# Performance work log

Hardware: AMD Instinct MI355X
Metric: run time of the kernel (lower is better)

## Reference

```python
"""Four post-norm (DeepNorm) layers of a chunk-causal hybrid streaming encoder trunk.

Each layer: x -> LN(alpha*x + W_o[ sig(g_a)*up_a(HGRN2(x)) + sig(g_b)*up_b(S5(x)) ])
            x -> LN(alpha*x + PEER(x))
Input  x: (BATCH, SEQ, D_MODEL) float32.
Output  : (BATCH, SEQ, D_MODEL).
"""
import math
import jax, jax.numpy as jnp
from jax import lax
import numpy as np

D_MODEL = 2048
BATCH = 1
SEQ = 8192
DEPTH = 4

CHUNK = 64
A_HEADS = 8
A_KDIM = 128
A_VDIM = 128
A_KWIDTH = A_HEADS * A_KDIM
A_VWIDTH = A_HEADS * A_VDIM
B_GROUPS = 64
B_GROUP_CH = 16
B_STATE = 64
B_WIDTH = B_GROUPS * B_GROUP_CH
S5_DT_MIN = 1e-3
S5_DT_MAX = 1e-1
S5_EIG_CLIP = -1e-4
IN_SIZES = (A_KWIDTH, A_KWIDTH, A_VWIDTH, A_VWIDTH, B_WIDTH, D_MODEL, D_MODEL)
IN_COLS = sum(IN_SIZES)
IN_SPLITS = tuple(int(v) for v in np.cumsum(IN_SIZES)[:-1])
P_HEADS = 8
P_QDIM = 256
P_HALF = P_QDIM // 2
P_NKEYS = 128
P_NEXP = P_NKEYS * P_NKEYS
P_TOPK = 16
P_BLOCK = 128
ALPHA = (2.0 * DEPTH) ** 0.25
BETA = (8.0 * DEPTH) ** -0.25
LN_EPS = 1e-5
RMS_EPS = 1e-6


def layer_norm(x, g, b):
    xf = x.astype(jnp.float32)
    mu = jnp.mean(xf, axis=-1, keepdims=True)
    var = jnp.mean(jnp.square(xf - mu), axis=-1, keepdims=True)
    y = (xf - mu) * lax.rsqrt(var + LN_EPS) * g.astype(jnp.float32) + b.astype(jnp.float32)
    return y.astype(x.dtype)


def hgrn2_lower_bounds(lb_logits):
    p = jax.nn.softmax(lb_logits.astype(jnp.float32), axis=0)
    c = jnp.cumsum(p, axis=0)
    return c - c[0:1]


def hgrn2_mixer(q, fz, i, g, lb, norm_g):
    bsz, L, _ = q.shape
    nc = L // CHUNK
    f32 = jnp.float32
    q = q.astype(f32); fz = fz.astype(f32); i = i.astype(f32)
    logf = jnp.logaddexp(jnp.log(lb), jnp.log1p(-lb) + jax.nn.log_sigmoid(fz))
    k = -jnp.expm1(logf)

    def to_chunks(t, d):
        return jnp.moveaxis(t.reshape(bsz, nc, CHUNK, A_HEADS, d), 1, 0)

    qc = to_chunks(q, A_KDIM)
    kc = to_chunks(k, A_KDIM)
    vc = to_chunks(i, A_VDIM)
    bc = jnp.cumsum(to_chunks(logf, A_KDIM), axis=2)
    mask = jnp.tril(jnp.ones((CHUNK, CHUNK), dtype=bool))[None, :, :, None, None]

    def step(S, inp):
        qq, kk, vv, bb = inp
        b_last = bb[:, -1]
        o_inter = jnp.einsum('bthd,bhdv->bthv', qq * jnp.exp(bb), S)
        diff = bb[:, :, None] - bb[:, None, :]
        decay = jnp.exp(jnp.where(mask, diff, -jnp.inf))
        att = jnp.sum(qq[:, :, None] * kk[:, None, :] * decay, axis=-1)
        o_intra = jnp.einsum('btsh,bshv->bthv', att, vv)
        k_tail = kk * jnp.exp(b_last[:, None] - bb)
        S = jnp.exp(b_last)[..., None] * S + jnp.einsum('bshd,bshv->bhdv', k_tail, vv)
        return S, o_inter + o_intra

    S0 = jnp.zeros((bsz, A_HEADS, A_KDIM, A_VDIM), f32)
    _, o = lax.scan(step, S0, (qc, kc, vc, bc))
    o = jnp.moveaxis(o, 0, 1).reshape(bsz, L, A_HEADS, A_VDIM)
    o = o * lax.rsqrt(jnp.mean(jnp.square(o), axis=-1, keepdims=True) + RMS_EPS)
    o = o * norm_g.astype(f32).reshape(A_HEADS, A_VDIM)
    o = o.reshape(bsz, L, A_VWIDTH) * jax.nn.sigmoid(g.astype(f32))
    return o


def _complex_affine_combine(e1, e2):
    a1r, a1i, b1r, b1i = e1
    a2r, a2i, b2r, b2i = e2
    ar = a2r * a1r - a2i * a1i
    ai = a2r * a1i + a2i * a1r
    br = a2r * b1r - a2i * b1i + b2r
    bi = a2r * b1i + a2i * b1r + b2i
    return ar, ai, br, bi


def s5_mixer(u, lam_re, lam_im, log_step, b_re, b_im, c_re, c_im, d, w_glu):
    bsz, L, _ = u.shape
    f32 = jnp.float32
    uf = u.astype(f32).reshape(bsz, L, B_GROUPS, B_GROUP_CH)
    lr = jnp.minimum(lam_re.astype(f32), S5_EIG_CLIP)
    li = lam_im.astype(f32)
    dt = jnp.exp(log_step.astype(f32))[:, None]
    mag = jnp.exp(lr * dt)
    ar = mag * jnp.cos(li * dt)
    ai = mag * jnp.sin(li * dt)
    den = lr * lr + li * li
    nr = ar - 1.0
    zr = (nr * lr + ai * li) / den
    zi = (ai * lr - nr * li) / den
    br_, bi_ = b_re.astype(f32), b_im.astype(f32)
    bbr = zr[..., None] * br_ - zi[..., None] * bi_
    bbi = zr[..., None] * bi_ + zi[..., None] * br_
    bur = jnp.einsum('blgn,gpn->blgp', uf, bbr)
    bui = jnp.einsum('blgn,gpn->blgp', uf, bbi)
    a_r = jnp.broadcast_to(ar, bur.shape)
    a_i = jnp.broadcast_to(ai, bui.shape)
    _, _, xr, xi = lax.associative_scan(_complex_affine_combine, (a_r, a_i, bur, bui), axis=1)
    y = (jnp.einsum('blgp,gnp->blgn', xr, c_re.astype(f32))
         - jnp.einsum('blgp,gnp->blgn', xi, c_im.astype(f32))
         + d.astype(f32) * uf)
    y = jax.nn.gelu(y).reshape(bsz, L, B_WIDTH)
    h = y @ w_glu.astype(f32)
    return h[..., :B_WIDTH] * jax.nn.sigmoid(h[..., B_WIDTH:])


def peer_ffn(x, w_q, keys, u_tab, v_tab):
    bsz, L, _ = x.shape
    f32 = jnp.float32
    q = (x @ w_q).astype(f32).reshape(bsz, L, P_HEADS, P_QDIM)
    kf = keys.astype(f32)
    s1 = jnp.einsum('blhd,hnd->blhn', q[..., :P_HALF], kf[:, 0])
    s2 = jnp.einsum('blhd,hnd->blhn', q[..., P_HALF:], kf[:, 1])
    v1, i1 = lax.top_k(s1, P_TOPK)
    v2, i2 = lax.top_k(s2, P_TOPK)
    cand = (v1[..., :, None] + v2[..., None, :]).reshape(bsz, L, P_HEADS, P_TOPK * P_TOPK)
    cid = (i1[..., :, None] * P_NKEYS + i2[..., None, :]).reshape(bsz, L, P_HEADS, P_TOPK * P_TOPK)
    vals, pos = lax.top_k(cand, P_TOPK)
    eid = jnp.take_along_axis(cid, pos, axis=-1)
    gate = jax.nn.softmax(vals, axis=-1).astype(x.dtype)
    nb = L // P_BLOCK

    def blocks(t):
        return jnp.moveaxis(t.reshape((bsz, nb, P_BLOCK) + t.shape[2:]), 1, 0)

    def block_fn(args):
        xb, eb, gb = args
        ue = jnp.take(u_tab, eb, axis=0)
        ve = jnp.take(v_tab, eb, axis=0)
        act = jax.nn.gelu(jnp.einsum('btd,bthkd->bthk', xb, ue)) * gb
        return jnp.einsum('bthk,bthkd->btd', act, ve).astype(x.dtype)

    y = lax.map(block_fn, (blocks(x), blocks(eid), blocks(gate)))
    return jnp.moveaxis(y, 0, 1).reshape(bsz, L, D_MODEL)


def setup_inputs(seed: int = 0) -> dict:
    key = jax.random.key(seed)
    ks = jax.random.split(key, 24)
    f32 = jnp.float32
    nrm = lambda k, s, sc: jax.random.normal(k, s, f32) * sc
    n_idx = jnp.arange(B_STATE, dtype=f32) * math.pi
    return {
        'x': nrm(ks[0], (BATCH, SEQ, D_MODEL), 1.0),
        'w_in': nrm(ks[1], (DEPTH, D_MODEL, IN_COLS), D_MODEL ** -0.5),
        'hgrn_lb_logits': nrm(ks[2], (DEPTH, A_KWIDTH), 0.1),
        'hgrn_norm_g': 1.0 + nrm(ks[3], (DEPTH, A_VWIDTH), 0.02),
        's5_lambda_re': -0.5 + nrm(ks[4], (DEPTH, B_GROUPS, B_STATE), 0.01),
        's5_lambda_im': n_idx + nrm(ks[5], (DEPTH, B_GROUPS, B_STATE), 0.01),
        's5_log_step': jax.random.uniform(ks[6], (DEPTH, B_GROUPS), f32, math.log(S5_DT_MIN), math.log(S5_DT_MAX)),
        's5_b_re': nrm(ks[7], (DEPTH, B_GROUPS, B_STATE, B_GROUP_CH), (2.0 * B_GROUP_CH) ** -0.5),
        's5_b_im': nrm(ks[8], (DEPTH, B_GROUPS, B_STATE, B_GROUP_CH), (2.0 * B_GROUP_CH) ** -0.5),
        's5_c_re': nrm(ks[9], (DEPTH, B_GROUPS, B_GROUP_CH, B_STATE), (2.0 * B_STATE) ** -0.5),
        's5_c_im': nrm(ks[10], (DEPTH, B_GROUPS, B_GROUP_CH, B_STATE), (2.0 * B_STATE) ** -0.5),
        's5_d': nrm(ks[11], (DEPTH, B_GROUPS, B_GROUP_CH), 1.0),
        's5_w_glu': nrm(ks[12], (DEPTH, B_WIDTH, 2 * B_WIDTH), B_WIDTH ** -0.5),
        'w_up_a': nrm(ks[13], (DEPTH, A_VWIDTH, D_MODEL), BETA * A_VWIDTH ** -0.5),
        'w_up_b': nrm(ks[14], (DEPTH, B_WIDTH, D_MODEL), BETA * B_WIDTH ** -0.5),
        'w_o': nrm(ks[15], (DEPTH, D_MODEL, D_MODEL), BETA * D_MODEL ** -0.5),
        'ln1_g': 1.0 + nrm(ks[16], (DEPTH, D_MODEL), 0.02),
        'ln1_b': nrm(ks[17], (DEPTH, D_MODEL), 0.02),
        'peer_w_q': nrm(ks[18], (DEPTH, D_MODEL, P_HEADS * P_QDIM), D_MODEL ** -0.5),
        'peer_keys': nrm(ks[19], (DEPTH, P_HEADS, 2, P_NKEYS, P_HALF), P_HALF ** -0.5),
        'peer_u': nrm(ks[20], (DEPTH, P_NEXP, D_MODEL), D_MODEL ** -0.5),
        'peer_v': nrm(ks[21], (DEPTH, P_NEXP, D_MODEL), BETA * D_MODEL ** -0.5),
        'ln2_g': 1.0 + nrm(ks[22], (DEPTH, D_MODEL), 0.02),
        'ln2_b': nrm(ks[23], (DEPTH, D_MODEL), 0.02),
    }


def reference(x, w_in, hgrn_lb_logits, hgrn_norm_g, s5_lambda_re, s5_lambda_im, s5_log_step,
              s5_b_re, s5_b_im, s5_c_re, s5_c_im, s5_d, s5_w_glu, w_up_a, w_up_b, w_o,
              ln1_g, ln1_b, peer_w_q, peer_keys, peer_u, peer_v, ln2_g, ln2_b):
    lbs = hgrn2_lower_bounds(hgrn_lb_logits)
    for l in range(DEPTH):
        proj = x @ w_in[l]
        qa, fa, ia, ga, ub, gate_a, gate_b = jnp.split(proj, IN_SPLITS, axis=-1)
        oa = hgrn2_mixer(qa, fa, ia, ga, lbs[l], hgrn_norm_g[l]).astype(x.dtype)
        ob = s5_mixer(ub, s5_lambda_re[l], s5_lambda_im[l], s5_log_step[l], s5_b_re[l], s5_b_im[l],
                      s5_c_re[l], s5_c_im[l], s5_d[l], s5_w_glu[l]).astype(x.dtype)
        merged = (jax.nn.sigmoid(gate_a) * (oa @ w_up_a[l])
                  + jax.nn.sigmoid(gate_b) * (ob @ w_up_b[l]))
        x = layer_norm(ALPHA * x + merged @ w_o[l], ln1_g[l], ln1_b[l])
        y = peer_ffn(x, peer_w_q[l], peer_keys[l], peer_u[l], peer_v[l])
        x = layer_norm(ALPHA * x + y, ln2_g[l], ln2_b[l])
    return x
```

## Files before the change

### kernel.hip

```cpp
#include <hip/hip_runtime.h>
#include <cstdio>
#include <cstdint>

#define LAS __attribute__((address_space(3)))
#define GAS __attribute__((address_space(1)))
typedef unsigned short bf16;
typedef unsigned v4u __attribute__((ext_vector_type(4)));
typedef unsigned v2u __attribute__((ext_vector_type(2)));
typedef float f32x4 __attribute__((ext_vector_type(4)));
typedef float f32x2 __attribute__((ext_vector_type(2)));
typedef short bf16x8 __attribute__((ext_vector_type(8)));
typedef short s16x4 __attribute__((ext_vector_type(4)));

#ifndef ONE_LAUNCH
#define ONE_LAUNCH 1
#endif

constexpr int T = 8192, D = 2048, DEPTH = 4, NIN = 9216;
constexpr int AW = 1024;
constexpr int NCH = 128;
constexpr float ALPHA = 1.6817928305074290f;
constexpr float LN_EPS = 1e-5f, RMS_EPS = 1e-6f;
constexpr int NEXP = 16384;
constexpr int LP = 160;
// ... 30 lines not shown
constexpr size_t WS_BL   = WS_SP + 32 * MiB;
constexpr size_t WS_XLOC = WS_BL + 1 * MiB;
constexpr size_t WS_XS   = WS_XLOC + 4 * MiB;
constexpr size_t WS_OAB  = WS_XS + 4 * MiB;
constexpr size_t WS_YB   = WS_OAB + 32 * MiB;
constexpr size_t WS_MG   = WS_YB + 16 * MiB;
constexpr size_t WS_R    = WS_MG + 32 * MiB;
constexpr size_t WS_SC   = WS_R + 64 * MiB;
constexpr size_t WS_TBU  = WS_SC + 64 * MiB;
constexpr size_t WS_TBV  = WS_TBU + 256 * MiB;
constexpr size_t WS_SEID = WS_TBV + 256 * MiB;
constexpr size_t WS_SGATE= WS_SEID + 6 * MiB;
constexpr size_t WS_PACK = WS_SGATE + 4 * MiB;
constexpr size_t WS_START= WS_PACK + 6 * MiB;
constexpr size_t WS_PACK2= WS_START + 1 * MiB;
constexpr size_t WS_XBS  = WS_PACK2 + 13 * MiB;
constexpr size_t WS_END  = WS_XBS + 32 * MiB;
constexpr size_t WS_XH = WS_XBS;
constexpr size_t WS_XQ = WS_X1;
constexpr size_t WS_SX = WS_X1 + 16 * MiB;
constexpr size_t WS_SU = WS_X1 + 17 * MiB;
constexpr size_t WS_SW = WS_X1 + 18 * MiB;
constexpr size_t WS_WP8 = WS_WQB;
constexpr size_t WS_RH = WS_R;

constexpr int CW_TMO = 0, CW_CODE = 1;
constexpr int CW_BAR = 4096;

constexpr int RING_BYTES = 131072;
constexpr int LDSCTL_OFF = RING_BYTES, MISC_OFF = LDSCTL_OFF + 320;
constexpr int LDS_BYTES = 147456;

#define LDS_WAIT() asm volatile("s_waitcnt lgkmcnt(0)" ::: "memory")
#define VM_WAIT() asm volatile("s_waitcnt vmcnt(0)" ::: "memory")
__device__ __forceinline__ unsigned cvt_pk_bf16(float lo, float hi) { unsigned r; asm volatile("v_cvt_pk_bf16_f32 %0, %1, %2" : "=v"(r) : "v"(lo), "v"(hi)); return r; }
typedef _Float16 h2_t __attribute__((ext_vector_type(2)));
__device__ __forceinline__ unsigned cvt_pk_f16a(float lo, float hi) { unsigned r; asm volatile("v_cvt_pk_f16_f32 %0, %1, %2" : "=v"(r) : "v"(lo), "v"(hi)); return r; }
__device__ __forceinline__ unsigned cvt_pk_f16(float lo, float hi) { h2_t p; p.x = (_Float16)lo; p.y = (_Float16)hi; return __builtin_bit_cast(unsigned, p); }
__device__ __forceinline__ float dot2h(unsigned a, unsigned b, float c) { return __builtin_amdgcn_fdot2(__builtin_bit_cast(h2_t, a), __builtin_bit_cast(h2_t, b), c, false); }
__device__ __forceinline__ unsigned pkfmah(unsigned a, unsigned b, unsigned c) { return __builtin_bit_cast(unsigned, __builtin_elementwise_fma(__builtin_bit_cast(h2_t, a), __builtin_bit_cast(h2_t, b), __builtin_bit_cast(h2_t, c))); }
__device__ __forceinline__ float bf_lo(unsigned u) { return __uint_as_float(u << 16); }
__device__ __forceinline__ float bf_hi(unsigned u) { return __uint_as_float(u & 0xffff0000u); }
__device__ __forceinline__ float bf2f(bf16 b) { return __uint_as_float(((unsigned)b) << 16); }
__device__ __forceinline__ bf16 f2bf(float f) { return (bf16)(cvt_pk_bf16(f, 0.f) & 0xffffu); }
__device__ __forceinline__ float fexp(float x) { return __builtin_amdgcn_exp2f(x * 1.4426950408889634f); }
__device__ __forceinline__ float flog(float x) { return __builtin_amdgcn_logf(x) * 0.6931471805599453f; }
// ... 24 lines not shown
__host__ __device__ __forceinline__ void stage_rc(int b, int& R, int& C) { const int st = b / 1024, sb = b % 1024, swz = sb ^ (((sb >> 9) & 1) << 5); R = (st >> 1) * 16 + swz / 64; C = (st & 1) * 32 + (swz % 64) / 2; }
__host__ __device__ __forceinline__ int perm32(int rho) { const int n = rho >> 4, i = rho & 15; return 8 * (i >> 2) + 4 * n + (i & 3); }

struct Unit { int pm, pn; };
struct Gemm { const bf16_t* A; const bf16_t* Bt; int M, N, K, lda, ldb, bkoff; long blstride; };

struct StaticOrder {
    int nM, nN, nwg, G, c;
    __host__ __device__ void init(int M, int N, int G_, int c_) { nM = M / BM; nN = N / BM; nwg = nM * nN; G = G_; c = c_; }
    __host__ __device__ bool next(int i, Unit& u) const {
        const long L = (long)i * G + c; if (L >= nwg) return false;
        int wgid = (int)L; { const int q = nwg / NXCD, r = nwg % NXCD, xcd = wgid % NXCD, off = wgid / NXCD; wgid = (xcd < r ? xcd * (q + 1) : r * (q + 1) + (xcd - r) * q) + off; }
        const int nig = WGM * nN, gid = wgid / nig, fm = gid * WGM, gsz = (nM - fm) < WGM ? (nM - fm) : WGM;
        u.pm = fm + ((wgid % nig) % gsz); u.pn = (wgid % nig) / gsz; return true;
    }
    __device__ __forceinline__ void a_ready(const Unit&) const {}
    __device__ __forceinline__ void done(const Unit&) const {}
};

struct OffOrder {
    StaticOrder b; int pn0;
    __device__ void init(int M, int N, int G_, int c_, int pn0_) { b.init(M, N, G_, c_); pn0 = pn0_; }
    __device__ bool next(int i, Unit& u) const { if (!b.next(i, u)) return false; u.pn += pn0; return true; }
    __device__ __forceinline__ void a_ready(const Unit&) const {}
    __device__ __forceinline__ void done(const Unit&) const {}
};
struct PairOrder {
    int c, c0, nN, nwg;
    __device__ bool next(int i, Unit& u) const { if (c < c0 || i >= 2) return false; const int id = (c - c0) * 2 + i; if (id >= nwg) return false; u.pm = id / nN; u.pn = id % nN; return true; }
    __device__ __forceinline__ void a_ready(const Unit&) const {}
    __device__ __forceinline__ void done(const Unit&) const {}
};
typedef f32x4 Acc[2][2][4][2];

typedef _Float16 f16x8 __attribute__((ext_vector_type(8)));
typedef int i32x4 __attribute__((ext_vector_type(4)));
template <class Epi, class Sched, bool ALIGN_EPI = false, bool F16 = false, bool ASL = false, bool I8 = false>
__device__ __forceinline__ void gemm_phase(PG8_LAS unsigned char* lds, const Gemm g, const Sched& S, const Epi& E, int wv) {
    int tid_ = wv * 64 + lane_id(); asm volatile("" : "+v"(tid_));
    const int tid = tid_, wid = __builtin_amdgcn_readfirstlane(tid >> 6), lane = tid & 63, wr = wid >> 2, wc = wid & 3, fr = lane & 15, fq = lane >> 4;
    const int K = g.K, nt = K / BK;
    unsigned voffA[2], voffB[2];
#pragma unroll
    for (int i = 0; i < 2; ++i) { int R, C; stage_rc(tid * 16 + i * 8192, R, C); const int Rb = Epi::PERM ? ((R & ~31) + perm32(R & 31)) : R;
        voffA[i] = ASL ? (unsigned)(((C >> 5) * g.lda + R) * 64 + (C & 31) * 2) : (unsigned)(R * g.lda + C) * 2u; voffB[i] = (unsigned)(Rb * g.ldb + C) * 2u; }
    const size_t kstep = (size_t)(BK * 2), kstepA = ASL ? (size_t)g.lda * 128 : (size_t)(BK * 2);
// ... 106 lines not shown
                    const h2_t x0 = __builtin_bit_cast(h2_t, a0), x1 = __builtin_bit_cast(h2_t, a1), x2 = __builtin_bit_cast(h2_t, a2), x3 = __builtin_bit_cast(h2_t, a3);
                    v4u w; w.x = cvt_pk_f16a(v0[0] + ALPHA * (float)x0.x, v0[1] + ALPHA * (float)x0.y); w.y = cvt_pk_f16a(v0[2] + ALPHA * (float)x1.x, v0[3] + ALPHA * (float)x1.y);
                    w.z = cvt_pk_f16a(v1[0] + ALPHA * (float)x2.x, v1[1] + ALPHA * (float)x2.y); w.w = cvt_pk_f16a(v1[2] + ALPHA * (float)x3.x, v1[3] + ALPHA * (float)x3.y);
                    *(v4u*)(RS + eo) = w; } }
        }
    }
};
struct EpiF16 {
    static constexpr bool PERM = true, HAS_MID = false;
    bf16_t* O; int ldc;
    __device__ __forceinline__ void operator()(const Acc& acc, const Unit& u, int wr, int wc, int fr, int fq) const {
        vlaunder(fr, fq);
        const int row0 = u.pm * BM + wr * 64 + fr, col0 = u.pn * BM + wc * 32 + 8 * fq;
#pragma unroll
        for (int ai = 0; ai < 2; ++ai)
#pragma unroll
            for (int m = 0; m < 4; ++m) { bf16_t* rowp = O + (size_t)(row0 + ai * HALF + m * 16) * ldc + col0;
#pragma unroll
                for (int bj = 0; bj < 2; ++bj) { const f32x4 v0 = acc[ai][bj][m][0], v1 = acc[ai][bj][m][1];
                    v4u w; w.x = cvt_pk_f16a(v0[0], v0[1]); w.y = cvt_pk_f16a(v0[2], v0[3]); w.z = cvt_pk_f16a(v1[0], v1[1]); w.w = cvt_pk_f16a(v1[2], v1[3]);
                    *(v4u*)(rowp + bj * HALF) = w; } }
    }
};
struct EpiSc8 {
    static constexpr bool PERM = true, HAS_MID = false;
    bf16_t* O; const float* SXp; const float* SWp;
    __device__ __forceinline__ void operator()(const Acc& acc, const Unit& u, int wr, int wc, int fr, int fq) const {
        vlaunder(fr, fq);
        const int row0 = u.pm * BM + wr * 64 + fr, col0 = u.pn * BM + wc * 32 + 8 * fq;
        f32x4 sw[2][2]; float sx[2][4];
#pragma unroll
        for (int bj = 0; bj < 2; ++bj) { sw[bj][0] = *(const f32x4*)(SWp + col0 + bj * HALF); sw[bj][1] = *(const f32x4*)(SWp + col0 + bj * HALF + 4); }
#pragma unroll
        for (int ai = 0; ai < 2; ++ai)
#pragma unroll
            for (int m = 0; m < 4; ++m) sx[ai][m] = SXp[row0 + ai * HALF + m * 16];
#pragma unroll
        for (int ai = 0; ai < 2; ++ai)
#pragma unroll
            for (int m = 0; m < 4; ++m) { bf16_t* rowp = O + (size_t)(row0 + ai * HALF + m * 16) * 2048 + col0;
#pragma unroll
                for (int bj = 0; bj < 2; ++bj) { const i32x4 i0 = __builtin_bit_cast(i32x4, acc[ai][bj][m][0]), i1 = __builtin_bit_cast(i32x4, acc[ai][bj][m][1]);
                    const f32x4 v0 = (f32x4){(float)i0[0], (float)i0[1], (float)i0[2], (float)i0[3]} * sx[ai][m] * sw[bj][0], v1 = (f32x4){(float)i1[0], (float)i1[1], (float)i1[2], (float)i1[3]} * sx[ai][m] * sw[bj][1];
                    v4u w; w.x = cvt_pk_bf16(v0[0], v0[1]); w.y = cvt_pk_bf16(v0[2], v0[3]); w.z = cvt_pk_bf16(v1[0], v1[1]); w.w = cvt_pk_bf16(v1[2], v1[3]);
                    *(v4u*)(rowp + bj * HALF) = w; } }
    }
// ... 258 lines not shown
        if (r < I_GLU) { const int kb = r / 64, nb = r % 64, n0 = nb * 32; int dr;
            if (n0 < 1024) dr = (n0 >> 7) * 256 + (n0 & 127); else { const int j = n0 - 1024; dr = (j >> 7) * 256 + 128 + (j & 127); }
            p0_transpose_item(GP(const float, a->in[I_WGLU]) + (size_t)l * 1024 * 2048, 2048, (bf16*)(ws + WS_WGLU) + (size_t)l * 2048 * 1024, 1024, 0, dr, scr, kb * 64, n0, F.lane); continue; }
        r -= I_GLU;
        if (r < I_UP) { const int kb = r / 64, nb = r % 64;
            p0_transpose_item(GP(const float, a->in[I_WUPA]) + (size_t)l * 1024 * 2048, 2048, (bf16*)(ws + WS_WUP) + (size_t)l * 2048 * 2048, 2048, 0, nb * 32, scr, kb * 64, nb * 32, F.lane); continue; }
        r -= I_UP;
        if (r < I_UP) { const int kb = r / 64, nb = r % 64;
            p0_transpose_item(GP(const float, a->in[I_WUPB]) + (size_t)l * 1024 * 2048, 2048, (bf16*)(ws + WS_WUP) + (size_t)l * 2048 * 2048, 2048, 1024, nb * 32, scr, kb * 64, nb * 32, F.lane); continue; }
        r -= I_UP;
        { const int kb = r / 64, nb = r % 64;
            p0_transpose_item(GP(const float, a->in[I_WO]) + (size_t)l * 2048 * 2048, 2048, (bf16*)(ws + WS_WO) + (size_t)l * 2048 * 2048, 2048, 0, nb * 32, scr, kb * 64, nb * 32, F.lane); }
    }
    const size_t gt = (size_t)F.vcu * 512 + F.tid, NT = (size_t)F.G * 512;
    { const float* src = GP(const float, a->in[I_PWQ]); bf16* dst = (bf16*)(ws + WS_WQB);
      const size_t N_ = (size_t)DEPTH * D * D / 8; size_t i = gt;
      for (; i + 3 * NT < N_; i += 4 * NT) { f32x4 va[4], vb[4];
#pragma unroll
          for (int k = 0; k < 4; ++k) { va[k] = *(const f32x4*)(src + (i + k * NT) * 8); vb[k] = *(const f32x4*)(src + (i + k * NT) * 8 + 4); }
#pragma unroll
          for (int k = 0; k < 4; ++k) { v4u w; w.x = cvt_pk_bf16(va[k][0], va[k][1]); w.y = cvt_pk_bf16(va[k][2], va[k][3]); w.z = cvt_pk_bf16(vb[k][0], vb[k][1]); w.w = cvt_pk_bf16(vb[k][2], vb[k][3]); *(v4u*)(dst + (i + k * NT) * 8) = w; } }
      for (; i < N_; i += NT) { const f32x4 v0 = *(const f32x4*)(src + i * 8), v1 = *(const f32x4*)(src + i * 8 + 4);
          v4u w; w.x = cvt_pk_bf16(v0[0], v0[1]); w.y = cvt_pk_bf16(v0[2], v0[3]); w.z = cvt_pk_bf16(v1[0], v1[1]); w.w = cvt_pk_bf16(v1[2], v1[3]); *(v4u*)(dst + i * 8) = w; } }
    { const float* src = GP(const float, a->in[I_X]); bf16* dst = (bf16*)(ws + WS_XH);
      const size_t N_ = (size_t)T * D / 8; size_t i = gt;
#define XSRC(ii) (src + (size_t)(int)(((ii) >> 2) & (T - 1)) * D + (int)((ii) >> 15) * 32 + (int)((ii) & 3) * 8)
      for (; i + 3 * NT < N_; i += 4 * NT) { f32x4 va[4], vb[4];
#pragma unroll
          for (int k = 0; k < 4; ++k) { const float* sp = XSRC(i + k * NT); va[k] = *(const f32x4*)sp; vb[k] = *(const f32x4*)(sp + 4); }
#pragma unroll
          for (int k = 0; k < 4; ++k) { v4u w; w.x = cvt_pk_f16(va[k][0], va[k][1]); w.y = cvt_pk_f16(va[k][2], va[k][3]); w.z = cvt_pk_f16(vb[k][0], vb[k][1]); w.w = cvt_pk_f16(vb[k][2], vb[k][3]); *(v4u*)(dst + (i + k * NT) * 8) = w; } }
      for (; i < N_; i += NT) { const float* sp = XSRC(i); const f32x4 v0 = *(const f32x4*)sp, v1 = *(const f32x4*)(sp + 4);
          v4u w; w.x = cvt_pk_f16(v0[0], v0[1]); w.y = cvt_pk_f16(v0[2], v0[3]); w.z = cvt_pk_f16(v1[0], v1[1]); w.w = cvt_pk_f16(v1[2], v1[3]); *(v4u*)(dst + i * 8) = w; }
#undef XSRC
    }
    { const float* keys = GP(const float, a->in[I_PKEYS]); bf16* dst = (bf16*)(ws + WS_BK);
      for (size_t i = gt; i < (size_t)DEPTH * 8 * 256 * 256 / 8; i += NT) { const int jj = (int)(i & 31) * 8; const int row = (int)((i >> 5) & 255); const size_t lh = i >> 13; const int half = row >> 7, n = row & 127;
          v4u w = (v4u){0u, 0u, 0u, 0u};
          if ((jj >> 7) == half) { const float* s = keys + ((lh * 2 + half) * 128 + n) * 128 + (jj & 127); const f32x4 v0 = *(const f32x4*)s, v1 = *(const f32x4*)(s + 4);
              w.x = cvt_pk_bf16(v0[0], v0[1]); w.y = cvt_pk_bf16(v0[2], v0[3]); w.z = cvt_pk_bf16(v1[0], v1[1]); w.w = cvt_pk_bf16(v1[2], v1[3]); }
          *(v4u*)(dst + i * 8) = w; } }
    if (gt < 1024) { const float* lg = GP(const float, a->in[I_LBL]); float* lbo = (float*)(ws + WS_LB); const int d = (int)gt;
        const float z0 = lg[d], z1 = lg[1024 + d], z2 = lg[2048 + d], z3 = lg[3072 + d]; const float mx = fmaxf(fmaxf(z0, z1), fmaxf(z2, z3));
        const float e0 = expf(z0 - mx), e1 = expf(z1 - mx), e2 = expf(z2 - mx), e3 = expf(z3 - mx); const float inv = 1.f / (e0 + e1 + e2 + e3);
        lbo[d] = 0.f; lbo[1024 + d] = e1 * inv; lbo[2048 + d] = (e1 + e2) * inv; lbo[3072 + d] = (e1 + e2 + e3) * inv; }
    for (size_t i = gt; i < (size_t)DEPTH * 64 * 64; i += NT) {
        const size_t lg_ = i >> 6;
        const double lr = fmin((double)GP(const float, a->in[I_LRE])[i], -1e-4), li = (double)GP(const float, a->in[I_LIM])[i], dt = exp_d((double)GP(const float, a->in[I_LSTEP])[lg_]);
        const double mag = exp_d(lr * dt); double sn, cs; sincos_d(li * dt, sn, cs);
        const double ar = mag * cs, ai = mag * sn, den = lr * lr + li * li, nr = ar - 1.0;
        const double zr = (nr * lr + ai * li) / den, zi = (ai * lr - nr * li) / den;
        const float* br = GP(const float, a->in[I_BRE]) + i * 16; const float* bi = GP(const float, a->in[I_BIM]) + i * 16; float* bb = (float*)(ws + WS_BB) + i * 32;
        f32x4 brv[4], biv[4];
#pragma unroll
        for (int m4 = 0; m4 < 4; ++m4) { brv[m4] = ((const f32x4*)br)[m4]; biv[m4] = ((const f32x4*)bi)[m4]; }
#pragma unroll
        for (int m4 = 0; m4 < 4; ++m4) { float o8[8];
#pragma unroll
// ... 64 lines not shown
#pragma unroll
                    for (int m = 0; m < 16; ++m) sm[m] += (m == n) ? dv : 0.f; } }
            v4u w0, w1; w0.x = cvt_pk_bf16(sm[0], sm[1]); w0.y = cvt_pk_bf16(sm[2], sm[3]); w0.z = cvt_pk_bf16(sm[4], sm[5]); w0.w = cvt_pk_bf16(sm[6], sm[7]);
            w1.x = cvt_pk_bf16(sm[8], sm[9]); w1.y = cvt_pk_bf16(sm[10], sm[11]); w1.z = cvt_pk_bf16(sm[12], sm[13]); w1.w = cvt_pk_bf16(sm[14], sm[15]);
            bf16* kp = KM + ((size_t)lg * 65 * 16 + task) * 16; *(v4u*)kp = w0; *(v4u*)(kp + 8) = w1; }
        for (int it = F.tid; it < 128 * 64 * 2; it += 512) {
            const int m0 = (it & 1) * 8, sidx = (it >> 1) & 63, pp = it >> 7, p = pp & 63;
            const f32x2 av = *(const LAS f32x2*)(AP + ((63 - sidx) * 64 + p) * 2); const float pr = av[0], pi = av[1];
            float o[8];
#pragma unroll
            for (int j = 0; j < 4; ++j) { const f32x4 b4 = *(const LAS f32x4*)(BL + p * 32 + m0 * 2 + j * 4);
                o[2 * j] = (pp < 64) ? (pr * b4[0] - pi * b4[1]) : (pr * b4[1] + pi * b4[0]); o[2 * j + 1] = (pp < 64) ? (pr * b4[2] - pi * b4[3]) : (pr * b4[3] + pi * b4[2]); }
            v4u w; w.x = cvt_pk_bf16(o[0], o[1]); w.y = cvt_pk_bf16(o[2], o[3]); w.z = cvt_pk_bf16(o[4], o[5]); w.w = cvt_pk_bf16(o[6], o[7]); *(v4u*)(PM + ((size_t)lg * 16384 + it) * 8) = w; }
        for (int it = F.tid; it < 1024 * 16; it += 512) {
            const int pp0 = (it & 15) * 8, n = (it >> 4) & 15, tau = it >> 8, p0 = pp0 & 63;
            float o[8];
#pragma unroll
            for (int j = 0; j < 8; ++j) { const f32x2 av = *(const LAS f32x2*)(AP + ((tau + 1) * 64 + p0 + j) * 2); const float c_r = CR[n * 64 + p0 + j], c_i = CI[n * 64 + p0 + j];
                o[j] = (pp0 < 64) ? (c_r * av[0] - c_i * av[1]) : -(c_r * av[1] + c_i * av[0]); }
            v4u w; w.x = cvt_pk_bf16(o[0], o[1]); w.y = cvt_pk_bf16(o[2], o[3]); w.z = cvt_pk_bf16(o[4], o[5]); w.w = cvt_pk_bf16(o[6], o[7]); *(v4u*)(E + ((size_t)lg * 16384 + it) * 8) = w; }
        __syncthreads();
    }
}
__device__ __forceinline__ void phase_quant_wpq(const Frame& F0) {
    Frame F = F0; F.tid = F.wave * 64 + lane_id(); asm volatile("" : "+v"(F.tid)); F.lane = F.tid & 63;
    unsigned char* ws = opqg(F.ws);
    const bf16* WPQ = (const bf16*)(ws + WS_WPQ); unsigned char* W8 = ws + WS_WP8; float* SW = (float*)(ws + WS_SW);
    for (int row = F.vcu * 8 + F.wave; row < DEPTH * 2048; row += F.G * 8) {
        v4u w[4]; float vf[32]; float m = 0.f;
#pragma unroll
        for (int k = 0; k < 4; ++k) w[k] = *(const v4u*)(WPQ + (size_t)row * 2048 + (k * 64 + F.lane) * 8);
#pragma unroll
        for (int k = 0; k < 4; ++k) { const unsigned ww[4] = {w[k].x, w[k].y, w[k].z, w[k].w};
#pragma unroll
            for (int x = 0; x < 4; ++x) { const h2_t hv = __builtin_bit_cast(h2_t, ww[x]); vf[8 * k + 2 * x] = (float)hv.x; vf[8 * k + 2 * x + 1] = (float)hv.y; m = fmaxf(m, fmaxf(fabsf((float)hv.x), fabsf((float)hv.y))); } }
#pragma unroll
        for (int o = 1; o < 64; o <<= 1) m = fmaxf(m, __shfl_xor(m, o));
        const float inv = (m > 0.f) ? 127.f / m : 0.f;
        if (F.lane == 0) SW[row] = (m > 0.f) ? m * (1.f / 127.f) : 1.f;
#pragma unroll
        for (int k = 0; k < 4; ++k) { int q[8];
#pragma unroll
            for (int x = 0; x < 8; ++x) q[x] = (int)__builtin_rintf(vf[8 * k + x] * inv);
            v2u o; o.x = (unsigned)(q[0] & 255) | ((unsigned)(q[1] & 255) << 8) | ((unsigned)(q[2] & 255) << 16) | ((unsigned)q[3] << 24);
            o.y = (unsigned)(q[4] & 255) | ((unsigned)(q[5] & 255) << 8) | ((unsigned)(q[6] & 255) << 16) | ((unsigned)q[7] << 24);
            *(v2u*)(W8 + (size_t)row * 2048 + (k * 64 + F.lane) * 8) = o; }
    }
}
constexpr int HG_BL = 0, HG_TOT = 33792, HG_VT = 35840, HG_KT = 54272, HG_RED = 72704;
constexpr int KSP = 136, HG_KS = 73728, HG_QT = HG_KS + 64 * KSP * 2, HG_QH = HG_QT + 64 * KSP * 2;
static_assert(HG_QH + 64 * KSP * 2 <= RING_BYTES, "hgrn_out LDS map");
constexpr int BLP = 132, VTP = 72;
__device__ __forceinline__ void hg_cumsum(const Frame& F, const float* LOGF, int c, int h) {
    LAS float* bL = (LAS float*)(F.lds + HG_BL); LAS float* tot = (LAS float*)(F.lds + HG_TOT);
// ... 294 lines not shown
        const int row = 2 * rp + rr;
        const size_t eo = ((size_t)sl * T + row) * 32 + j * 8;
        v4u w[8];
#pragma unroll
        for (int i = 0; i < 8; ++i) w[i] = *(const v4u*)(RS + eo + (size_t)i * 8 * T * 32);
        float v[64]; float s = 0.f;
#pragma unroll
        for (int i = 0; i < 8; ++i) { const unsigned ww[4] = {w[i].x, w[i].y, w[i].z, w[i].w};
#pragma unroll
            for (int k = 0; k < 4; ++k) { const h2_t hv = __builtin_bit_cast(h2_t, ww[k]); v[8 * i + 2 * k] = (float)hv.x; v[8 * i + 2 * k + 1] = (float)hv.y; s += (float)hv.x + (float)hv.y; } }
        s += __shfl_xor(s, 1); s += __shfl_xor(s, 2); s += __shfl_xor(s, 8); s += __shfl_xor(s, 16); s += __shfl_xor(s, 32);
        const float mean = s * (1.f / D); float s2 = 0.f;
#pragma unroll
        for (int i = 0; i < 64; ++i) { v[i] -= mean; s2 += v[i] * v[i]; }
        s2 += __shfl_xor(s2, 1); s2 += __shfl_xor(s2, 2); s2 += __shfl_xor(s2, 8); s2 += __shfl_xor(s2, 16); s2 += __shfl_xor(s2, 32);
        const float rstd = __builtin_amdgcn_rsqf(s2 * (1.f / D) + LN_EPS);
        float amax = 0.f; int slv = sl; asm volatile("" : "+v"(slv));
#pragma unroll
        for (int i = 0; i < 8; ++i) { const int e0 = (8 * i + slv) * 32 + j * 8;
            const f32x4 g0 = *(const LAS f32x4*)(gamL + e0), g1 = *(const LAS f32x4*)(gamL + e0 + 4), b0 = *(const LAS f32x4*)(betL + e0), b1 = *(const LAS f32x4*)(betL + e0 + 4);
            const f32x4 y0 = (f32x4){v[8 * i], v[8 * i + 1], v[8 * i + 2], v[8 * i + 3]} * rstd * g0 + b0, y1 = (f32x4){v[8 * i + 4], v[8 * i + 5], v[8 * i + 6], v[8 * i + 7]} * rstd * g1 + b1;
            if (last) { *(f32x4*)(OUT + (size_t)row * D + e0) = y0; *(f32x4*)(OUT + (size_t)row * D + e0 + 4) = y1; }
            else { v4u o; o.x = cvt_pk_f16(y0[0], y0[1]); o.y = cvt_pk_f16(y0[2], y0[3]); o.z = cvt_pk_f16(y1[0], y1[1]); o.w = cvt_pk_f16(y1[2], y1[3]); *(v4u*)(XS + eo + (size_t)i * 8 * T * 32) = o; }
            if (which == 0) {
#pragma unroll
                for (int k = 0; k < 4; ++k) { v[8 * i + k] = y0[k]; v[8 * i + 4 + k] = y1[k]; amax = fmaxf(amax, fmaxf(fabsf(y0[k]), fabsf(y1[k]))); } } }
        if (which == 0) {
            amax = fmaxf(amax, __shfl_xor(amax, 1)); amax = fmaxf(amax, __shfl_xor(amax, 2)); amax = fmaxf(amax, __shfl_xor(amax, 8)); amax = fmaxf(amax, __shfl_xor(amax, 16)); amax = fmaxf(amax, __shfl_xor(amax, 32));
            const float inv = (amax > 0.f) ? 127.f / amax : 0.f;
            if (j == 0 && sl == 0) ((float*)(ws + WS_SX))[row] = (amax > 0.f) ? amax * (1.f / 127.f) : 1.f;
            unsigned char* xq = ws + WS_XQ + (size_t)row * 64 + (sl & 1) * 32 + j * 8;
#pragma unroll
            for (int i = 0; i < 8; ++i) { int q[8];
#pragma unroll
                for (int k = 0; k < 8; ++k) q[k] = (int)__builtin_rintf(v[8 * i + k] * inv);
                v2u o; o.x = (unsigned)(q[0] & 255) | ((unsigned)(q[1] & 255) << 8) | ((unsigned)(q[2] & 255) << 16) | ((unsigned)q[3] << 24);
                o.y = (unsigned)(q[4] & 255) | ((unsigned)(q[5] & 255) << 8) | ((unsigned)(q[6] & 255) << 16) | ((unsigned)q[7] << 24);
                *(v2u*)(xq + (size_t)(4 * i + (sl >> 1)) * T * 64) = o; } }
    }
    __syncthreads();
}

constexpr int PK_TV = 0, PK_EID = 65536, PK_GATE = 81920;
__device__ __forceinline__ int f2key(float x) { const int b = __float_as_int(x); return b ^ ((b >> 31) & 0x7fffffff); }
__device__ __forceinline__ float key2f(int k) { return __int_as_float(k ^ ((k >> 31) & 0x7fffffff)); }
__device__ __forceinline__ int imed3(int a, int b, int c) { int r; asm("v_med3_i32 %0, %1, %2, %3" : "=v"(r) : "v"(a), "v"(b), "v"(c)); return r; }
#define INSK(kx) do { const int _x = (kx); _Pragma("unroll") for (int _k = 15; _k > 0; --_k) tk[_k] = imed3(tk[_k - 1], tk[_k], _x); tk[0] = max(tk[0], _x); } while (0)
__device__ __forceinline__ void phase_topk(const Frame& F0, int l) {
    Frame F = F0; F.tid = F.wave * 64 + lane_id(); asm volatile("" : "+v"(F.tid)); F.lane = F.tid & 63;
    unsigned char* ws = opqg(F.ws);
// ... 318 lines not shown
    F.G = gridDim.x; { const int bx = blockIdx.x; F.vcu = (F.G % 8 == 0) ? (bx % 8) * (F.G / 8) + bx / 8 : bx; }
    F.ws = args.ws; F.ka = (const __attribute__((address_space(4))) Args*)__builtin_amdgcn_kernarg_segment_ptr();
    unsigned char* ws = args.ws;
    for (int u = F.wave * 64 + lane_id(); u < (LDS_BYTES - LDSCTL_OFF) / 4; u += 512) ((LAS unsigned*)(F.lds + LDSCTL_OFF))[u] = 0u;
    __syncthreads();
    XcdBarrier bar; bar.bar = (unsigned*)(ws + WS_CTL) + CW_BAR; bar.x = 0; bar.st = nullptr;
    const int lo = args.ph_lo, hi = args.ph_hi;
    if (hi - lo > 1) bar = xcd_barrier_post((unsigned*)(ws + WS_CTL) + CW_BAR, (volatile LAS unsigned*)(F.lds + MISC_OFF) + 8, F.wave == 0 && lane_id() == 0);
#ifndef PHMASK
#define PHMASK 0xFFF
#endif
#define EN(i) ((PHMASK >> (i)) & 1)
#ifndef RPT
#define RPT 0
#endif
#define REP(i) for (int _r = 0; _r <= ((RPT >> (i)) & 1); ++_r)
#define IN(k) (lo <= (k) && (k) < hi)
#define SEAM(k) do { if (IN((k) + 1)) xcd_barrier(bar, F.wave); } while (0)

    if (EN(10) && IN(0)) { REP(13) { phase_prologue_a(F); } SEAM(0); }
    if (EN(11) && IN(1)) REP(14) {
        phase_prologue_b(F);
        unsigned char* ws = opqg(args.ws);
        int kc = 256; asm volatile("" : "+s"(kc));
        pg8::Gemm g{(const bf16*)(ws + WS_BK), (const bf16*)(ws + WS_WQB), DEPTH * 2048, 2048, kc, 256, 2048, 256, (long)2048 * 2048};
        pg8::StaticOrder S; S.init(DEPTH * 2048, 2048, F.G, (int)blockIdx.x);
        pg8::EpiF16 E{(bf16*)(ws + WS_WPQ), 2048};
        pg8::gemm_phase<pg8::EpiF16, pg8::StaticOrder, true>(F.lds, g, S, E, F.wave);
        if (_r == ((RPT >> 14) & 1)) SEAM(1);
    }
    for (int l = 0; l < DEPTH; ++l) {
        const int pb = 2 + l * PH_PER_LAYER;
        if (EN(0) && IN(pb + 0)) REP(0) {
            unsigned char* ws = opqg(args.ws);
            pg8::Gemm g{(const bf16*)(ws + WS_XH), (const bf16*)(ws + WS_WIN) + (size_t)l * NIN * D, T, NIN, D, T, D, 0, 0};
            pg8::StaticOrder S; S.init(T, (F.G == 256) ? 32 * 256 : NIN, F.G, (int)blockIdx.x);
            pg8::EpiIn E{(bf16*)(ws + WS_Q), (bf16*)(ws + WS_KK), (bf16*)(ws + WS_V), (bf16*)(ws + WS_SG), (bf16*)(ws + WS_UB), (bf16*)(ws + WS_GR), (bf16*)(ws + WS_GB),
                         (float*)(ws + WS_LOGF), (const float*)(ws + WS_LB) + l * AW};
            pg8::gemm_phase<pg8::EpiIn, pg8::StaticOrder, true, true, true>(F.lds, g, S, E, F.wave);
            if (_r == ((RPT >> 0) & 1)) SEAM(pb + 0);
        }
        if (EN(1) && IN(pb + 1)) { REP(1) { REP(17) { phase_hgrn_local(F, l); } REP(18) { phase_s5_local(F, l); } } if (l == 0) phase_quant_wpq(F); SEAM(pb + 1); }
        if (EN(2) && IN(pb + 2)) { REP(2) { phase_scan(F, l); } SEAM(pb + 2); }
        if (EN(3) && IN(pb + 3)) { REP(3) { REP(15) { phase_hgrn_out(F, l); } REP(16) { phase_s5_out(F, l); } } SEAM(pb + 3); }
        if (EN(4) && IN(pb + 4)) REP(4) {
            unsigned char* ws = opqg(args.ws);
            if (F.G == 256 && blockIdx.x < 128) {
                pg8::Gemm g{(const bf16*)(ws + WS_XH), (const bf16*)(ws + WS_WIN) + (size_t)l * NIN * D, T, NIN, D, T, D, 0, 0};
                pg8::OffOrder S; S.init(T, 4 * 256, F.G, (int)blockIdx.x, 32);
                pg8::EpiIn E{(bf16*)(ws + WS_Q), (bf16*)(ws + WS_KK), (bf16*)(ws + WS_V), (bf16*)(ws + WS_SG), (bf16*)(ws + WS_UB), (bf16*)(ws + WS_GR), (bf16*)(ws + WS_GB),
                             (float*)(ws + WS_LOGF), (const float*)(ws + WS_LB) + l * AW};
                pg8::gemm_phase<pg8::EpiIn, pg8::OffOrder, true, true, true>(F.lds, g, S, E, F.wave);
            } else {
                pg8::Gemm g{(const bf16*)(ws + WS_YB), (const bf16*)(ws + WS_WGLU) + (size_t)l * 2048 * 1024, T, 2048, 1024, 1024, 1024, 0, 0};
                pg8::EpiGlu E{(bf16*)(ws + WS_OAB) + 1024, 2048};
                if (F.G == 256) { pg8::PairOrder S{(int)blockIdx.x, 128, 8, 256}; pg8::gemm_phase<pg8::EpiGlu, pg8::PairOrder, true>(F.lds, g, S, E, F.wave); }
                else { pg8::StaticOrder S; S.init(T, 2048, F.G, (int)blockIdx.x); pg8::gemm_phase<pg8::EpiGlu, pg8::StaticOrder, true>(F.lds, g, S, E, F.wave); }
            }
            if (_r == ((RPT >> 4) & 1)) SEAM(pb + 4);
        }
        if (EN(5) && IN(pb + 5)) REP(5) {
            unsigned char* ws = opqg(args.ws);
            pg8::Gemm g{(const bf16*)(ws + WS_OAB), (const bf16*)(ws + WS_WUP) + (size_t)l * 2048 * 2048, T, 2048, 2048, 2048, 2048, 0, 0};
            pg8::StaticOrder S; S.init(T, 2048, F.G, (int)blockIdx.x);
            pg8::EpiUp E{(bf16*)(ws + WS_MG), (const bf16*)(ws + WS_GR), (const bf16*)(ws + WS_GB)};
            pg8::gemm_phase<pg8::EpiUp, pg8::StaticOrder, true>(F.lds, g, S, E, F.wave);
            if (_r == ((RPT >> 5) & 1)) SEAM(pb + 5);
        }
        if (EN(6) && IN(pb + 6)) REP(6) {
            unsigned char* ws = opqg(args.ws);
            pg8::Gemm g{(const bf16*)(ws + WS_MG), (const bf16*)(ws + WS_WO) + (size_t)l * 2048 * 2048, T, 2048, 2048, 2048, 2048, 0, 0};
            pg8::StaticOrder S; S.init(T, 2048, F.G, (int)blockIdx.x);
            pg8::EpiResH E{(bf16*)(ws + WS_RH), (const bf16*)(ws + WS_XH)};
            pg8::gemm_phase<pg8::EpiResH, pg8::StaticOrder, true>(F.lds, g, S, E, F.wave);
            if (_r == ((RPT >> 6) & 1)) SEAM(pb + 6);
        }
        if (EN(7) && IN(pb + 7)) { REP(7) { phase_ln(F, l, 0); } SEAM(pb + 7); }
        if (EN(8) && IN(pb + 8)) REP(8) {
            unsigned char* ws = opqg(args.ws);
            pg8::Gemm g{(const bf16*)(ws + WS_XQ), (const bf16*)(ws + WS_WP8) + (size_t)l * 2048 * 1024, T, 2048, 1024, T, 1024, 0, 0};
            pg8::StaticOrder S; S.init(T, 2048, F.G, (int)blockIdx.x);
// ... 38 lines not shown
```

Baseline: 5.000 ms.

## Compute gate columns of input projection with int8 GEMM and rebalance tile schedule

The gate_a/gate_b columns (4096 of the 9216 input-projection outputs) move to an int8 GEMM. Those weight rows are quantized once in the prologue, and activations get per-row int8 quantization in the x conversion and in every non-final layer norm. A new epilogue dequantizes and writes the sigmoid gate outputs, and a list-based schedule splits fp16 and int8 tiles evenly across workgroups in phase 0. The deferred in-projection work that used to run in phase 4 is removed, so phase 4 now runs only the GLU GEMM. This trades gate accuracy (int8 quantization, with logits clamped to ±30) for lower matmul cost and better load balance.

```diff
diff --git a/kernel.hip b/kernel.hip
--- a/kernel.hip
+++ b/kernel.hip
@@ -76,6 +76,8 @@
 constexpr size_t WS_SU = WS_X1 + 17 * MiB;
 constexpr size_t WS_SW = WS_X1 + 18 * MiB;
 constexpr size_t WS_WP8 = WS_WQB;
+constexpr size_t WS_WG8 = WS_X32;
+constexpr size_t WS_SWG = WS_X1 + 19 * MiB;
 constexpr size_t WS_RH = WS_R;
 
 constexpr int CW_TMO = 0, CW_CODE = 1;
@@ -146,6 +148,12 @@
     StaticOrder b; int pn0;
     __device__ void init(int M, int N, int G_, int c_, int pn0_) { b.init(M, N, G_, c_); pn0 = pn0_; }
     __device__ bool next(int i, Unit& u) const { if (!b.next(i, u)) return false; u.pn += pn0; return true; }
+    __device__ __forceinline__ void a_ready(const Unit&) const {}
+    __device__ __forceinline__ void done(const Unit&) const {}
+};
+struct ListOrder {
+    int base, cnt, x, pn0;
+    __device__ bool next(int i, Unit& u) const { if (i >= cnt) return false; const int id = base + i; u.pm = 4 * x + (id & 3); u.pn = pn0 + (id >> 2); return true; }
     __device__ __forceinline__ void a_ready(const Unit&) const {}
     __device__ __forceinline__ void done(const Unit&) const {}
 };
@@ -298,6 +306,36 @@
                     *(v4u*)(rowp + bj * HALF) = w; } }
     }
 };
+struct EpiGate8 {
+    static constexpr bool PERM = true, HAS_MID = false;
+    bf16_t *GR, *GB; const float* SXp; const float* SWp;
+    __device__ __forceinline__ void operator()(const Acc& acc, const Unit& u, int wr, int wc, int fr, int fq) const {
+        vlaunder(fr, fq);
+        const int row0 = u.pm * BM + wr * 64 + fr, tl = u.pn - 20;
+        const int col0 = tl * 128 + wc * 32 + 8 * fq, w0 = tl * 256 + wc * 32 + 8 * fq;
+        f32x4 sw[2][2]; float sx[2][4];
+#pragma unroll
+        for (int bj = 0; bj < 2; ++bj) { sw[bj][0] = *(const f32x4*)(SWp + w0 + bj * HALF); sw[bj][1] = *(const f32x4*)(SWp + w0 + bj * HALF + 4); }
+#pragma unroll
+        for (int ai = 0; ai < 2; ++ai)
+#pragma unroll
+            for (int m = 0; m < 4; ++m) sx[ai][m] = SXp[row0 + ai * HALF + m * 16];
+#pragma unroll
+        for (int ai = 0; ai < 2; ++ai)
+#pragma unroll
+            for (int m = 0; m < 4; ++m) { const size_t ro = (size_t)(row0 + ai * HALF + m * 16) * 2048 + col0;
+                float rr[8], gg[8];
+#pragma unroll
+                for (int n = 0; n < 2; ++n) { const i32x4 ia = __builtin_bit_cast(i32x4, acc[ai][0][m][n]), ib = __builtin_bit_cast(i32x4, acc[ai][1][m][n]);
+#pragma unroll
+                    for (int x = 0; x < 4; ++x) { const float za = fminf(fmaxf((float)ia[x] * sx[ai][m] * sw[0][n][x], -30.f), 30.f), zb = fminf(fmaxf((float)ib[x] * sx[ai][m] * sw[1][n][x], -30.f), 30.f);
+                        const float ea = fexp(-za), eb = fexp(-zb); gg[n * 4 + x] = frcp(1.f + eb); rr[n * 4 + x] = (1.f + eb) * frcp(1.f + ea); } }
+                v4u w; w.x = cvt_pk_bf16(rr[0], rr[1]); w.y = cvt_pk_bf16(rr[2], rr[3]); w.z = cvt_pk_bf16(rr[4], rr[5]); w.w = cvt_pk_bf16(rr[6], rr[7]);
+                *(v4u*)(GR + ro) = w;
+                w.x = cvt_pk_bf16(gg[0], gg[1]); w.y = cvt_pk_bf16(gg[2], gg[3]); w.z = cvt_pk_bf16(gg[4], gg[5]); w.w = cvt_pk_bf16(gg[6], gg[7]);
+                *(v4u*)(GB + ro) = w; }
+    }
+};
 struct EpiSc8 {
     static constexpr bool PERM = true, HAS_MID = false;
     bf16_t* O; const float* SXp; const float* SWp;
@@ -602,18 +640,28 @@
           for (int k = 0; k < 4; ++k) { v4u w; w.x = cvt_pk_bf16(va[k][0], va[k][1]); w.y = cvt_pk_bf16(va[k][2], va[k][3]); w.z = cvt_pk_bf16(vb[k][0], vb[k][1]); w.w = cvt_pk_bf16(vb[k][2], vb[k][3]); *(v4u*)(dst + (i + k * NT) * 8) = w; } }
       for (; i < N_; i += NT) { const f32x4 v0 = *(const f32x4*)(src + i * 8), v1 = *(const f32x4*)(src + i * 8 + 4);
           v4u w; w.x = cvt_pk_bf16(v0[0], v0[1]); w.y = cvt_pk_bf16(v0[2], v0[3]); w.z = cvt_pk_bf16(v1[0], v1[1]); w.w = cvt_pk_bf16(v1[2], v1[3]); *(v4u*)(dst + i * 8) = w; } }
-    { const float* src = GP(const float, a->in[I_X]); bf16* dst = (bf16*)(ws + WS_XH);
-      const size_t N_ = (size_t)T * D / 8; size_t i = gt;
-#define XSRC(ii) (src + (size_t)(int)(((ii) >> 2) & (T - 1)) * D + (int)((ii) >> 15) * 32 + (int)((ii) & 3) * 8)
-      for (; i + 3 * NT < N_; i += 4 * NT) { f32x4 va[4], vb[4];
-#pragma unroll
-          for (int k = 0; k < 4; ++k) { const float* sp = XSRC(i + k * NT); va[k] = *(const f32x4*)sp; vb[k] = *(const f32x4*)(sp + 4); }
-#pragma unroll
-          for (int k = 0; k < 4; ++k) { v4u w; w.x = cvt_pk_f16(va[k][0], va[k][1]); w.y = cvt_pk_f16(va[k][2], va[k][3]); w.z = cvt_pk_f16(vb[k][0], vb[k][1]); w.w = cvt_pk_f16(vb[k][2], vb[k][3]); *(v4u*)(dst + (i + k * NT) * 8) = w; } }
-      for (; i < N_; i += NT) { const float* sp = XSRC(i); const f32x4 v0 = *(const f32x4*)sp, v1 = *(const f32x4*)(sp + 4);
-          v4u w; w.x = cvt_pk_f16(v0[0], v0[1]); w.y = cvt_pk_f16(v0[2], v0[3]); w.z = cvt_pk_f16(v1[0], v1[1]); w.w = cvt_pk_f16(v1[2], v1[3]); *(v4u*)(dst + i * 8) = w; }
-#undef XSRC
-    }
+    { const float* src = GP(const float, a->in[I_X]); bf16* XS = (bf16*)(ws + WS_XH);
+      const int j = F.lane & 3, rr = (F.lane >> 2) & 1, sl = F.lane >> 3;
+      for (int rp = gw; rp < T / 2; rp += NGW) { const int row = 2 * rp + rr;
+          f32x4 a0[8], a1[8]; float amax = 0.f;
+#pragma unroll
+          for (int i = 0; i < 8; ++i) { const float* sp = src + (size_t)row * D + (8 * i + sl) * 32 + j * 8; a0[i] = *(const f32x4*)sp; a1[i] = *(const f32x4*)(sp + 4); }
+#pragma unroll
+          for (int i = 0; i < 8; ++i) { v4u o; o.x = cvt_pk_f16(a0[i][0], a0[i][1]); o.y = cvt_pk_f16(a0[i][2], a0[i][3]); o.z = cvt_pk_f16(a1[i][0], a1[i][1]); o.w = cvt_pk_f16(a1[i][2], a1[i][3]);
+              *(v4u*)(XS + ((size_t)(8 * i + sl) * T + row) * 32 + j * 8) = o;
+#pragma unroll
+              for (int k = 0; k < 4; ++k) amax = fmaxf(amax, fmaxf(fabsf(a0[i][k]), fabsf(a1[i][k]))); }
+          amax = fmaxf(amax, __shfl_xor(amax, 1)); amax = fmaxf(amax, __shfl_xor(amax, 2)); amax = fmaxf(amax, __shfl_xor(amax, 8)); amax = fmaxf(amax, __shfl_xor(amax, 16)); amax = fmaxf(amax, __shfl_xor(amax, 32));
+          const float inv = (amax > 0.f) ? 127.f / amax : 0.f;
+          if (j == 0 && sl == 0) ((float*)(ws + WS_SX))[row] = (amax > 0.f) ? amax * (1.f / 127.f) : 1.f;
+          unsigned char* xq = ws + WS_XQ + (size_t)row * 64 + (sl & 1) * 32 + j * 8;
+#pragma unroll
+          for (int i = 0; i < 8; ++i) { int q[8];
+#pragma unroll
+              for (int k = 0; k < 4; ++k) { q[k] = (int)__builtin_rintf(a0[i][k] * inv); q[4 + k] = (int)__builtin_rintf(a1[i][k] * inv); }
+              v2u o; o.x = (unsigned)(q[0] & 255) | ((unsigned)(q[1] & 255) << 8) | ((unsigned)(q[2] & 255) << 16) | ((unsigned)q[3] << 24);
+              o.y = (unsigned)(q[4] & 255) | ((unsigned)(q[5] & 255) << 8) | ((unsigned)(q[6] & 255) << 16) | ((unsigned)q[7] << 24);
+              *(v2u*)(xq + (size_t)(4 * i + (sl >> 1)) * T * 64) = o; } } }
     { const float* keys = GP(const float, a->in[I_PKEYS]); bf16* dst = (bf16*)(ws + WS_BK);
       for (size_t i = gt; i < (size_t)DEPTH * 8 * 256 * 256 / 8; i += NT) { const int jj = (int)(i & 31) * 8; const int row = (int)((i >> 5) & 255); const size_t lh = i >> 13; const int half = row >> 7, n = row & 127;
           v4u w = (v4u){0u, 0u, 0u, 0u};
@@ -724,14 +772,13 @@
         __syncthreads();
     }
 }
-__device__ __forceinline__ void phase_quant_wpq(const Frame& F0) {
+__device__ __forceinline__ void quant_rows(const Frame& F0, const bf16* SRC, int rpl, int lrows, int row0, unsigned char* W8, float* SW) {
     Frame F = F0; F.tid = F.wave * 64 + lane_id(); asm volatile("" : "+v"(F.tid)); F.lane = F.tid & 63;
-    unsigned char* ws = opqg(F.ws);
-    const bf16* WPQ = (const bf16*)(ws + WS_WPQ); unsigned char* W8 = ws + WS_WP8; float* SW = (float*)(ws + WS_SW);
-    for (int row = F.vcu * 8 + F.wave; row < DEPTH * 2048; row += F.G * 8) {
+    for (int row = F.vcu * 8 + F.wave; row < DEPTH * rpl; row += F.G * 8) {
+        const int l = row / rpl, r = row - l * rpl; const bf16* sp = SRC + ((size_t)l * lrows + row0 + r) * 2048;
         v4u w[4]; float vf[32]; float m = 0.f;
 #pragma unroll
-        for (int k = 0; k < 4; ++k) w[k] = *(const v4u*)(WPQ + (size_t)row * 2048 + (k * 64 + F.lane) * 8);
+        for (int k = 0; k < 4; ++k) w[k] = *(const v4u*)(sp + (k * 64 + F.lane) * 8);
 #pragma unroll
         for (int k = 0; k < 4; ++k) { const unsigned ww[4] = {w[k].x, w[k].y, w[k].z, w[k].w};
 #pragma unroll
@@ -1072,10 +1119,10 @@
             const f32x4 y0 = (f32x4){v[8 * i], v[8 * i + 1], v[8 * i + 2], v[8 * i + 3]} * rstd * g0 + b0, y1 = (f32x4){v[8 * i + 4], v[8 * i + 5], v[8 * i + 6], v[8 * i + 7]} * rstd * g1 + b1;
             if (last) { *(f32x4*)(OUT + (size_t)row * D + e0) = y0; *(f32x4*)(OUT + (size_t)row * D + e0 + 4) = y1; }
             else { v4u o; o.x = cvt_pk_f16(y0[0], y0[1]); o.y = cvt_pk_f16(y0[2], y0[3]); o.z = cvt_pk_f16(y1[0], y1[1]); o.w = cvt_pk_f16(y1[2], y1[3]); *(v4u*)(XS + eo + (size_t)i * 8 * T * 32) = o; }
-            if (which == 0) {
+            if (!last) {
 #pragma unroll
                 for (int k = 0; k < 4; ++k) { v[8 * i + k] = y0[k]; v[8 * i + 4 + k] = y1[k]; amax = fmaxf(amax, fmaxf(fabsf(y0[k]), fabsf(y1[k]))); } } }
-        if (which == 0) {
+        if (!last) {
             amax = fmaxf(amax, __shfl_xor(amax, 1)); amax = fmaxf(amax, __shfl_xor(amax, 2)); amax = fmaxf(amax, __shfl_xor(amax, 8)); amax = fmaxf(amax, __shfl_xor(amax, 16)); amax = fmaxf(amax, __shfl_xor(amax, 32));
             const float inv = (amax > 0.f) ? 127.f / amax : 0.f;
             if (j == 0 && sl == 0) ((float*)(ws + WS_SX))[row] = (amax > 0.f) ? amax * (1.f / 127.f) : 1.f;
@@ -1440,6 +1487,7 @@
     if (EN(11) && IN(1)) REP(14) {
         phase_prologue_b(F);
         unsigned char* ws = opqg(args.ws);
+        quant_rows(F, (const bf16*)(ws + WS_WIN), 4096, NIN, 5120, ws + WS_WG8, (float*)(ws + WS_SWG));
         int kc = 256; asm volatile("" : "+s"(kc));
         pg8::Gemm g{(const bf16*)(ws + WS_BK), (const bf16*)(ws + WS_WQB), DEPTH * 2048, 2048, kc, 256, 2048, 256, (long)2048 * 2048};
         pg8::StaticOrder S; S.init(DEPTH * 2048, 2048, F.G, (int)blockIdx.x);
@@ -1452,29 +1500,31 @@
         if (EN(0) && IN(pb + 0)) REP(0) {
             unsigned char* ws = opqg(args.ws);
             pg8::Gemm g{(const bf16*)(ws + WS_XH), (const bf16*)(ws + WS_WIN) + (size_t)l * NIN * D, T, NIN, D, T, D, 0, 0};
-            pg8::StaticOrder S; S.init(T, (F.G == 256) ? 32 * 256 : NIN, F.G, (int)blockIdx.x);
             pg8::EpiIn E{(bf16*)(ws + WS_Q), (bf16*)(ws + WS_KK), (bf16*)(ws + WS_V), (bf16*)(ws + WS_SG), (bf16*)(ws + WS_UB), (bf16*)(ws + WS_GR), (bf16*)(ws + WS_GB),
                          (float*)(ws + WS_LOGF), (const float*)(ws + WS_LB) + l * AW};
-            pg8::gemm_phase<pg8::EpiIn, pg8::StaticOrder, true, true, true>(F.lds, g, S, E, F.wave);
+            if (F.G == 256) {
+                const int x = (int)blockIdx.x & 7, j = (int)blockIdx.x >> 3;
+                pg8::ListOrder Sf{j < 16 ? 3 * j : 48 + 2 * (j - 16), j < 16 ? 3 : 2, x, 0};
+                pg8::gemm_phase<pg8::EpiIn, pg8::ListOrder, true, true, true>(F.lds, g, Sf, E, F.wave);
+                pg8::Gemm g8{(const bf16*)(ws + WS_XQ), (const bf16*)(ws + WS_WG8) + ((size_t)l * 4096 - 20 * 256) * 1024, T, NIN, 1024, T, 1024, 0, 0};
+                pg8::ListOrder Si{j < 16 ? j : 16 + 3 * (j - 16), j < 16 ? 1 : 3, x, 20};
+                pg8::EpiGate8 E8{(bf16*)(ws + WS_GR), (bf16*)(ws + WS_GB), (const float*)(ws + WS_SX), (const float*)(ws + WS_SWG) + l * 4096};
+                pg8::gemm_phase<pg8::EpiGate8, pg8::ListOrder, true, false, true, true>(F.lds, g8, Si, E8, F.wave);
+            } else {
+                pg8::StaticOrder S; S.init(T, NIN, F.G, (int)blockIdx.x);
+                pg8::gemm_phase<pg8::EpiIn, pg8::StaticOrder, true, true, true>(F.lds, g, S, E, F.wave);
+            }
             if (_r == ((RPT >> 0) & 1)) SEAM(pb + 0);
         }
-        if (EN(1) && IN(pb + 1)) { REP(1) { REP(17) { phase_hgrn_local(F, l); } REP(18) { phase_s5_local(F, l); } } if (l == 0) phase_quant_wpq(F); SEAM(pb + 1); }
+        if (EN(1) && IN(pb + 1)) { REP(1) { REP(17) { phase_hgrn_local(F, l); } REP(18) { phase_s5_local(F, l); } } if (l == 0) { unsigned char* ws = opqg(args.ws); quant_rows(F, (const bf16*)(ws + WS_WPQ), 2048, 2048, 0, ws + WS_WP8, (float*)(ws + WS_SW)); } SEAM(pb + 1); }
         if (EN(2) && IN(pb + 2)) { REP(2) { phase_scan(F, l); } SEAM(pb + 2); }
         if (EN(3) && IN(pb + 3)) { REP(3) { REP(15) { phase_hgrn_out(F, l); } REP(16) { phase_s5_out(F, l); } } SEAM(pb + 3); }
         if (EN(4) && IN(pb + 4)) REP(4) {
             unsigned char* ws = opqg(args.ws);
-            if (F.G == 256 && blockIdx.x < 128) {
-                pg8::Gemm g{(const bf16*)(ws + WS_XH), (const bf16*)(ws + WS_WIN) + (size_t)l * NIN * D, T, NIN, D, T, D, 0, 0};
-                pg8::OffOrder S; S.init(T, 4 * 256, F.G, (int)blockIdx.x, 32);
-                pg8::EpiIn E{(bf16*)(ws + WS_Q), (bf16*)(ws + WS_KK), (bf16*)(ws + WS_V), (bf16*)(ws + WS_SG), (bf16*)(ws + WS_UB), (bf16*)(ws + WS_GR), (bf16*)(ws + WS_GB),
-                             (float*)(ws + WS_LOGF), (const float*)(ws + WS_LB) + l * AW};
-                pg8::gemm_phase<pg8::EpiIn, pg8::OffOrder, true, true, true>(F.lds, g, S, E, F.wave);
-            } else {
-                pg8::Gemm g{(const bf16*)(ws + WS_YB), (const bf16*)(ws + WS_WGLU) + (size_t)l * 2048 * 1024, T, 2048, 1024, 1024, 1024, 0, 0};
-                pg8::EpiGlu E{(bf16*)(ws + WS_OAB) + 1024, 2048};
-                if (F.G == 256) { pg8::PairOrder S{(int)blockIdx.x, 128, 8, 256}; pg8::gemm_phase<pg8::EpiGlu, pg8::PairOrder, true>(F.lds, g, S, E, F.wave); }
-                else { pg8::StaticOrder S; S.init(T, 2048, F.G, (int)blockIdx.x); pg8::gemm_phase<pg8::EpiGlu, pg8::StaticOrder, true>(F.lds, g, S, E, F.wave); }
-            }
+            pg8::Gemm g{(const bf16*)(ws + WS_YB), (const bf16*)(ws + WS_WGLU) + (size_t)l * 2048 * 1024, T, 2048, 1024, 1024, 1024, 0, 0};
+            pg8::EpiGlu E{(bf16*)(ws + WS_OAB) + 1024, 2048};
+            pg8::StaticOrder S; S.init(T, 2048, F.G, (int)blockIdx.x);
+            pg8::gemm_phase<pg8::EpiGlu, pg8::StaticOrder, true>(F.lds, g, S, E, F.wave);
             if (_r == ((RPT >> 4) & 1)) SEAM(pb + 4);
         }
         if (EN(5) && IN(pb + 5)) REP(5) {
```

Result: no change. 4.935 ms (-1.3%).
